# Kernel tuning notes

Measured on AMD Instinct MI355X. Metric: run time of the kernel, lower is better.

## Reference

```python
"""Hybrid decoder layer: parallel DSA-style indexer-selected sparse attention and
FoX-style forgetting attention over the same RMS-normalised input, merged by
per-channel sigmoid gates (Griffin-style) and one output projection, then a
SwiGLU FFN and a gated per-layer input embedding, then a final RMSNorm.

Inputs:  x (BATCH, SEQ, D_MODEL) f32, p (DEPTH, BATCH, SEQ, 256) f32,
         positions (BATCH, SEQ) int32, per-layer parameters stacked on DEPTH.
Output:  (BATCH, SEQ, D_MODEL).
"""
import jax
import jax.numpy as jnp
from jax import lax
import numpy as np

D_MODEL = 2048
BATCH = 2
SEQ = 4096
DEPTH = 1

HEAD_DIM = 128
HA = 8
HA_KV = 2
H_IDX = 16
D_IDX = 64
TOPK_MAX = 256
HB = 8
ROPE_THETA = 500000.0
ROT_A = HEAD_DIM // 4
ROT_IDX = D_IDX // 4
Q_BLOCK = 128
D_FF = -(-8 * D_MODEL // (3 * 256)) * 256
D_PLE = 256
EPS = 1e-6
NEG_INF = float('-inf')

SPLIT_SIZES = (
    HA * HEAD_DIM,
    HA_KV * HEAD_DIM,
    HA_KV * HEAD_DIM,
    H_IDX * D_IDX,
    D_IDX,
    H_IDX,
    HB * HEAD_DIM,
    HB * HEAD_DIM,
    HB * HEAD_DIM,
    HB,
    D_MODEL,
    D_MODEL,
)
N_IN = sum(SPLIT_SIZES)


def rmsnorm(x, g):
    xf = x.astype(jnp.float32)
    xf = xf * lax.rsqrt(jnp.mean(xf * xf, axis=-1, keepdims=True) + EPS)
    return (xf * g.astype(jnp.float32)).astype(x.dtype)


def partial_rope(x, pos, rot):
    half = rot // 2
    inv_freq = ROPE_THETA ** (-jnp.arange(half, dtype=jnp.float32) / half)
    ang = pos.astype(jnp.float32)[:, :, None] * inv_freq
    cos = jnp.cos(ang)[:, :, None, :]
    sin = jnp.sin(ang)[:, :, None, :]
    x1 = x[..., :half].astype(jnp.float32)
    x2 = x[..., half:rot].astype(jnp.float32)
    rotated = jnp.concatenate([x1 * cos - x2 * sin, x2 * cos + x1 * sin], axis=-1).astype(x.dtype)
    return jnp.concatenate([rotated, x[..., rot:]], axis=-1)


def to_blocks(a):
    b, t = a.shape[:2]
    return jnp.moveaxis(a.reshape(b, t // Q_BLOCK, Q_BLOCK, *a.shape[2:]), 1, 0)


def from_blocks(a):
    a = jnp.moveaxis(a, 0, 1)
    return a.reshape(a.shape[0], a.shape[1] * a.shape[2], *a.shape[3:])


def dsa_sparse_attention(q, k, v, q_idx, k_idx, w_idx, top_k):
    t_len = q.shape[1]
    group = HA // HA_KV
    scale = HEAD_DIM ** -0.5
    key_pos = jnp.arange(t_len)
    t_blocks = key_pos.reshape(t_len // Q_BLOCK, Q_BLOCK)
    gather = jax.vmap(lambda table, idx: table[idx])

    def block(args):
        qb, qib, wib, tb = args
        nb = qb.shape[0]
        dots = jnp.einsum('bqhd,bsd->bqhs', qib, k_idx).astype(jnp.float32)
        score = jnp.einsum('bqh,bqhs->bqs', wib.astype(jnp.float32), jax.nn.relu(dots))
        causal = key_pos[None, :] <= tb[:, None]
        score = jnp.where(causal[None], score, NEG_INF)
        _, sel = lax.top_k(score, top_k)
        valid = sel <= tb[None, :, None]
        k_sel = gather(k, sel)
        v_sel = gather(v, sel)
        qg = qb.reshape(nb, Q_BLOCK, HA_KV, group, HEAD_DIM)
        logits = jnp.einsum('bqngd,bqsnd->bqngs', qg, k_sel).astype(jnp.float32) * scale
        logits = jnp.where(valid[:, :, None, None, :], logits, NEG_INF)
        prob = jax.nn.softmax(logits, axis=-1).astype(v.dtype)
        out = jnp.einsum('bqngs,bqsnd->bqngd', prob, v_sel)
        return out.reshape(nb, Q_BLOCK, HA * HEAD_DIM)

    out = lax.map(block, (to_blocks(q), to_blocks(q_idx), to_blocks(w_idx), t_blocks))
    return from_blocks(out)


def forgetting_attention(q, k, v, log_fcum):
    t_len = q.shape[1]
    scale = HEAD_DIM ** -0.5
    key_pos = jnp.arange(t_len)
    t_blocks = key_pos.reshape(t_len // Q_BLOCK, Q_BLOCK)
    c_keys = jnp.swapaxes(log_fcum, 1, 2)

    def block(args):
        qb, cb, tb = args
        nb = qb.shape[0]
        logits = jnp.einsum('bqhd,bshd->bhqs', qb, k).astype(jnp.float32) * scale
        logits = logits + jnp.swapaxes(cb, 1, 2)[..., None] - c_keys[:, :, None, :]
        causal = key_pos[None, :] <= tb[:, None]
        logits = jnp.where(causal[None, None], logits, NEG_INF)
        prob = jax.nn.softmax(logits, axis=-1).astype(v.dtype)
        out = jnp.einsum('bhqs,bshd->bqhd', prob, v)
        return out.reshape(nb, Q_BLOCK, HB * HEAD_DIM)

    out = lax.map(block, (to_blocks(q), to_blocks(log_fcum), t_blocks))
    return from_blocks(out)


def setup_inputs(seed: int = 0) -> dict:
    key = jax.random.key(seed)
    ks = jax.random.split(key, 17)
    f32 = jnp.float32

    def normal(k, shape, fan_in):
        return jax.random.normal(k, shape, f32) * fan_in ** -0.5

    def gain(k, shape):
        return 1.0 + 0.05 * jax.random.normal(k, shape, f32)

    wa = HA * HEAD_DIM
    wb = HB * HEAD_DIM
    return {
        'x': jax.random.normal(ks[0], (BATCH, SEQ, D_MODEL), f32),
        'p': jax.random.normal(ks[1], (DEPTH, BATCH, SEQ, D_PLE), f32),
        'positions': jnp.broadcast_to(jnp.arange(SEQ, dtype=jnp.int32), (BATCH, SEQ)),
        'g_mix': gain(ks[2], (DEPTH, D_MODEL)),
        'w_in': normal(ks[3], (DEPTH, D_MODEL, N_IN), D_MODEL),
        'b_f': 1.0 + 0.5 * jax.random.normal(ks[4], (DEPTH, HB), f32),
        'w_o_a': normal(ks[5], (DEPTH, wa, D_MODEL), wa),
        'w_o_b': normal(ks[6], (DEPTH, wb, D_MODEL), wb),
        'w_out': normal(ks[7], (DEPTH, D_MODEL, D_MODEL), D_MODEL),
        'g_ffn': gain(ks[8], (DEPTH, D_MODEL)),
        'w_ffn_gate': normal(ks[9], (DEPTH, D_MODEL, D_FF), D_MODEL),
        'w_ffn_up': normal(ks[10], (DEPTH, D_MODEL, D_FF), D_MODEL),
        'w_ffn_down': normal(ks[11], (DEPTH, D_FF, D_MODEL), D_FF),
        'g_ple': gain(ks[12], (DEPTH, D_MODEL)),
        'w_ple_gate': normal(ks[13], (DEPTH, D_MODEL, D_MODEL), D_MODEL),
        'w_ple_proj': normal(ks[14], (DEPTH, D_PLE, D_MODEL), D_PLE),
        'g_final': gain(ks[15], (D_MODEL,)),
    }


def reference(x, p, positions, g_mix, w_in, b_f, w_o_a, w_o_b, w_out, g_ffn,
              w_ffn_gate, w_ffn_up, w_ffn_down, g_ple, w_ple_gate, w_ple_proj, g_final):
    b, t_len, _ = x.shape
    top_k = min(TOPK_MAX, t_len // 4)
    split_at = [int(s) for s in np.cumsum(SPLIT_SIZES)[:-1]]
    for i in range(DEPTH):
        h = rmsnorm(x, g_mix[i])
        proj = h @ w_in[i]
        (q_a, k_a, v_a, q_i, k_i, w_i, q_b, k_b, v_b, f_b, gate_a, gate_b) = jnp.split(proj, split_at, axis=-1)

        q_a = partial_rope(q_a.reshape(b, t_len, HA, HEAD_DIM), positions, ROT_A)
        k_a = partial_rope(k_a.reshape(b, t_len, HA_KV, HEAD_DIM), positions, ROT_A)
        v_a = v_a.reshape(b, t_len, HA_KV, HEAD_DIM)
        q_i = partial_rope(q_i.reshape(b, t_len, H_IDX, D_IDX), positions, ROT_IDX)
        k_i = partial_rope(k_i[:, :, None, :], positions, ROT_IDX)[:, :, 0, :]
        w_i = w_i * (H_IDX ** -0.5 * D_IDX ** -0.5)
        out_a = dsa_sparse_attention(q_a, k_a, v_a, q_i, k_i, w_i, top_k)

        log_f = jax.nn.log_sigmoid(f_b.astype(jnp.float32) + b_f[i].astype(jnp.float32))
        log_fcum = jnp.cumsum(log_f, axis=1)
        out_b = forgetting_attention(q_b.reshape(b, t_len, HB, HEAD_DIM),
                                     k_b.reshape(b, t_len, HB, HEAD_DIM),
                                     v_b.reshape(b, t_len, HB, HEAD_DIM), log_fcum)

        y_a = out_a @ w_o_a[i]
        y_b = out_b @ w_o_b[i]
        mixed = jax.nn.sigmoid(gate_a) * y_a + jax.nn.sigmoid(gate_b) * y_b
        x = x + mixed @ w_out[i]

        h = rmsnorm(x, g_ffn[i])
        x = x + (jax.nn.silu(h @ w_ffn_gate[i]) * (h @ w_ffn_up[i])) @ w_ffn_down[i]

        h = rmsnorm(x, g_ple[i])
        x = x + jax.nn.sigmoid(h @ w_ple_gate[i]) * (p[i] @ w_ple_proj[i])
    return rmsnorm(x, g_final)
```

## Files before the change

kernel.hip:

```cpp
#include <hip/hip_runtime.h>
#include <hip/hip_cooperative_groups.h>
#include <stdint.h>
#include <cstdio>

#define LAS __attribute__((address_space(3)))
typedef _Float16 h16;
typedef _Float16 h16x8 __attribute__((ext_vector_type(8)));
typedef _Float16 h16x4 __attribute__((ext_vector_type(4)));
typedef _Float16 h16x2 __attribute__((ext_vector_type(2)));
typedef float f32x4 __attribute__((ext_vector_type(4)));
typedef float f32x2 __attribute__((ext_vector_type(2)));
typedef unsigned u32x4 __attribute__((ext_vector_type(4)));
typedef unsigned u32x2 __attribute__((ext_vector_type(2)));
typedef unsigned long long u64;
__device__ __forceinline__ int lane_id() { int r; asm volatile("v_mbcnt_lo_u32_b32 %0, -1, 0\n\tv_mbcnt_hi_u32_b32 %0, -1, %0" : "=v"(r)); return r; }

constexpr int NBATCH = 2, T = 4096, MTOK = NBATCH * T, DM = 2048;
constexpr int HA = 8, HAKV = 2, HIDX = 16, DIDX = 64, HB = 8, HD = 128;
constexpr int N_IN = 9816, N_INP = 9984, DFF = 5632, DPLE = 256, TOPK = 256;
constexpr float EPS = 1e-6f;
constexpr float ATT_SCALE = 0.08838834764831845f;

constexpr size_t MiB = 1u << 20;
constexpr size_t WS_CTL = 0;
// ... 22 lines not shown
struct StaticOrder {
    int nM, nN, nwg, G, c;
    __host__ __device__ void init(int M, int N, int G_, int c_) { nM = M / BM; nN = N / BM; nwg = nM * nN; G = G_; c = c_; }
    __host__ __device__ bool next(int i, Unit& u) const {
        const long L = (long)i * G + c; if (L >= nwg) return false;
        int wgid = (int)L; { const int q = nwg / NXCD, r = nwg % NXCD, xcd = wgid % NXCD, off = wgid / NXCD; wgid = (xcd < r ? xcd * (q + 1) : r * (q + 1) + (xcd - r) * q) + off; }
        const int nig = WGM * nN, gid = wgid / nig, fm = gid * WGM, gsz = (nM - fm) < WGM ? (nM - fm) : WGM;
        u.pm = fm + ((wgid % nig) % gsz); u.pn = (wgid % nig) / gsz; return true;
    }
};
template <class Epi>
__device__ __forceinline__ void gemm_phase(LAS unsigned char* lds, const Gemm g, const StaticOrder& S, const Epi& E, int wv) {
    int tid = wv * 64 + lane_id(); asm volatile("" : "+v"(tid));
    const int wid = __builtin_amdgcn_readfirstlane(tid >> 6), lane = tid & 63, wr = wid >> 2, wc = wid & 3, fr = lane & 15, fq = lane >> 4;
    const int K = g.K, nt = K / BK;
    unsigned voffA[2], voffBp[2];
#pragma unroll
    for (int i = 0; i < 2; ++i) { int R, C; stage_rc(tid * 16 + i * 8192, R, C); voffA[i] = (unsigned)(R * K + C) * 2u; voffBp[i] = (unsigned)(((R & ~31) + perm32(R & 31)) * K + C) * 2u; }
    const size_t kstep = (size_t)(BK * 2);
    const size_t hstep = (size_t)HALF * K * 2;
    const size_t tstep = 2 * hstep;
    const unsigned ldsw = (unsigned)wid * 1024u;
    const int aoff = lds_byte(wr * 64 + fr, fq * 8), boff = lds_byte(wc * 32 + fr, fq * 8);
#define PG8_SA(b, h) (((b) * 2 + (h)) * HTB)
#define PG8_SB(b, h) ((4 + (b) * 2 + (h)) * HTB)
#define PG8_STAGE(bufoff, gbase) do { _Pragma("unroll") for (int _i = 0; _i < 2; ++_i) \
        __builtin_amdgcn_global_load_lds((const unsigned*)((const char*)(gbase) + voffA[_i]), (LAS unsigned*)(lds + (bufoff) + ldsw + _i * 8192), 16, 0, 0); } while (0)
#define PG8_STAGEB(bufoff, gbase, pf) do { _Pragma("unroll") for (int _i = 0; _i < 2; ++_i) \
        __builtin_amdgcn_global_load_lds((const unsigned*)((const char*)(gbase) + ((pf) ? voffBp[_i] : voffA[_i])), (LAS unsigned*)(lds + (bufoff) + ldsw + _i * 8192), 16, 0, 0); } while (0)
#define PG8_LDA(dst, b, h) do { _Pragma("unroll") for (int m = 0; m < 4; ++m) _Pragma("unroll") for (int k = 0; k < 2; ++k) dst[m][k] = *(const LAS h16x8*)(lds + PG8_SA(b, h) + aoff + m * 2048 + k * 1024); } while (0)
#define PG8_LDB(dst, b, h) do { _Pragma("unroll") for (int n = 0; n < 2; ++n) _Pragma("unroll") for (int k = 0; k < 2; ++k) dst[n][k] = *(const LAS h16x8*)(lds + PG8_SB(b, h) + boff + n * 2048 + k * 1024); } while (0)
#define PG8_MMA(ai, bj, At, Bt) do { __builtin_amdgcn_s_setprio(1); _Pragma("unroll") for (int m = 0; m < 4; ++m) _Pragma("unroll") for (int n = 0; n < 2; ++n) _Pragma("unroll") for (int k = 0; k < 2; ++k) \
        acc[ai][bj][m][n] = __builtin_amdgcn_mfma_f32_16x16x32_f16(Bt[n][k], At[m][k], acc[ai][bj][m][n], 0, 0, 0); __builtin_amdgcn_s_setprio(0); } while (0)
#define PG8_WAIT_V(n) asm volatile("s_waitcnt vmcnt(" #n ")" ::: "memory")
#define PG8_WAIT_L(n) asm volatile("s_waitcnt lgkmcnt(" #n ")" ::: "memory")
#define PG8_BAR __builtin_amdgcn_s_barrier()
#define PG8_SCHED __builtin_amdgcn_sched_barrier(0)
    Unit cur, nxt; int ui = 0;
    if (!S.next(0, cur)) return;
    f32x4 acc[2][2][4][2];
#pragma unroll
    for (int a = 0; a < 2; ++a)
#pragma unroll
        for (int b = 0; b < 2; ++b)
#pragma unroll
            for (int m = 0; m < 4; ++m)
#pragma unroll
                for (int n = 0; n < 2; ++n) acc[a][b][m][n] = (f32x4){0.f, 0.f, 0.f, 0.f};
    h16x8 At[4][2], B0[2][2], B1[2][2];
    const char* cA = (const char*)g.A + (size_t)cur.pm * tstep; const char* cB = (const char*)g.Bt + (size_t)cur.pn * tstep;
    bool pfc = Epi::perm(cur.pn);
    PG8_STAGEB(PG8_SB(0, 0), cB, pfc); PG8_STAGE(PG8_SA(0, 0), cA); PG8_STAGEB(PG8_SB(0, 1), cB + hstep, pfc); PG8_STAGE(PG8_SA(0, 1), cA + hstep);
    if (wr == 1) PG8_BAR;
    PG8_WAIT_V(4); PG8_BAR;
    PG8_STAGEB(PG8_SB(1, 0), cB + kstep, pfc); PG8_STAGE(PG8_SA(1, 0), cA + kstep); PG8_STAGEB(PG8_SB(1, 1), cB + hstep + kstep, pfc);
    PG8_WAIT_V(6); PG8_BAR;
    for (;;) {
        const bool has_next = S.next(ui + 1, nxt);
        const char* nA = has_next ? (const char*)g.A + (size_t)nxt.pm * tstep : cA; const char* nB = has_next ? (const char*)g.Bt + (size_t)nxt.pn * tstep : cB;
        const bool pfn = has_next ? Epi::perm(nxt.pn) : pfc;
        for (int t = 0; t < nt; t += 2) {
            const bool last = (t == nt - 2);
            const char* a1 = cA + (size_t)(t + 1) * kstep;
            const char* a2 = last ? nA : cA + (size_t)(t + 2) * kstep; const char* b2 = last ? nB : cB + (size_t)(t + 2) * kstep;
            const char* a3 = a2 + kstep; const char* b3 = b2 + kstep;
            const bool pf2 = last ? pfn : pfc;
            PG8_LDB(B0, 0, 0); PG8_SCHED; PG8_LDA(At, 0, 0); PG8_STAGE(PG8_SA(1, 1), a1 + hstep);
            PG8_WAIT_L(8); PG8_BAR; PG8_WAIT_L(0); PG8_MMA(0, 0, At, B0); PG8_BAR; PG8_SCHED;
            PG8_LDB(B1, 0, 1); PG8_STAGEB(PG8_SB(0, 0), b2, pf2);
            PG8_BAR; PG8_WAIT_L(0); PG8_MMA(0, 1, At, B1); PG8_BAR;
            PG8_LDA(At, 0, 1); PG8_STAGE(PG8_SA(0, 0), a2);
            PG8_BAR; PG8_WAIT_L(0); PG8_MMA(1, 0, At, B0); PG8_BAR; PG8_SCHED;
            PG8_STAGEB(PG8_SB(0, 1), b2 + hstep, pf2);
            PG8_WAIT_V(6); PG8_BAR; PG8_MMA(1, 1, At, B1); PG8_BAR;
            PG8_LDB(B0, 1, 0); PG8_SCHED; PG8_LDA(At, 1, 0); PG8_STAGE(PG8_SA(0, 1), a2 + hstep);
            PG8_WAIT_L(8); PG8_BAR; PG8_WAIT_L(0); PG8_MMA(0, 0, At, B0); PG8_BAR; PG8_SCHED;
            PG8_LDB(B1, 1, 1); PG8_STAGEB(PG8_SB(1, 0), b3, pf2);
            PG8_BAR; PG8_WAIT_L(0); PG8_MMA(0, 1, At, B1); PG8_BAR;
            PG8_LDA(At, 1, 1); PG8_STAGE(PG8_SA(1, 0), a3);
            PG8_BAR; PG8_WAIT_L(0); PG8_MMA(1, 0, At, B0); PG8_BAR; PG8_SCHED;
            PG8_STAGEB(PG8_SB(1, 1), b3 + hstep, pf2);
            PG8_WAIT_V(6); PG8_BAR; PG8_MMA(1, 1, At, B1); PG8_BAR;
        }
        E(acc, cur, wr, wc, fr, fq);
        if (!has_next) break;
#pragma unroll
        for (int a = 0; a < 2; ++a)
#pragma unroll
            for (int b = 0; b < 2; ++b)
#pragma unroll
                for (int m = 0; m < 4; ++m)
#pragma unroll
                    for (int n = 0; n < 2; ++n) acc[a][b][m][n] = (f32x4){0.f, 0.f, 0.f, 0.f};
        cur = nxt; cA = nA; cB = nB; pfc = pfn; ++ui;
    }
    PG8_WAIT_V(0);
    if (wr == 0) PG8_BAR;
    PG8_BAR;
#undef PG8_SA
#undef PG8_SB
#undef PG8_STAGE
#undef PG8_STAGEB
#undef PG8_LDA
#undef PG8_LDB
#undef PG8_MMA
#undef PG8_WAIT_V
#undef PG8_WAIT_L
#undef PG8_BAR
#undef PG8_SCHED
}
}
using pg8::Unit;
typedef f32x4 Acc[2][2][4][2];

__device__ __forceinline__ void st4h(h16* p, f32x4 v) { h16x4 o; o[0] = (h16)v[0]; o[1] = (h16)v[1]; o[2] = (h16)v[2]; o[3] = (h16)v[3]; *(h16x4*)p = o; }
__device__ __forceinline__ void st8h(h16* p, f32x4 a, f32x4 b) { h16x8 o; o[0] = (h16)a[0]; o[1] = (h16)a[1]; o[2] = (h16)a[2]; o[3] = (h16)a[3]; o[4] = (h16)b[0]; o[5] = (h16)b[1]; o[6] = (h16)b[2]; o[7] = (h16)b[3]; *(h16x8*)p = o; }
__device__ __forceinline__ void ld8h(const h16* p, f32x4& a, f32x4& b) { const h16x8 o = *(const h16x8*)p; a = (f32x4){(float)o[0], (float)o[1], (float)o[2], (float)o[3]}; b = (f32x4){(float)o[4], (float)o[5], (float)o[6], (float)o[7]}; }
__device__ __forceinline__ f32x4 ld4h(const h16* p) { const h16x4 o = *(const h16x4*)p; return (f32x4){(float)o[0], (float)o[1], (float)o[2], (float)o[3]}; }
__device__ __forceinline__ float sigmoidf_(float x) { return __builtin_amdgcn_rcpf(1.0f + __expf(-x)); }
__device__ __forceinline__ float logsigmoidf_(float z) { return fminf(z, 0.f) - __logf(1.0f + __expf(-fabsf(z))); }
__device__ __forceinline__ float wave_sum(float v) {
#pragma unroll
    for (int o = 1; o < 64; o <<= 1) v += __shfl_xor(v, o);
    return v;
}

struct EpiInProj {
    static __device__ __forceinline__ bool perm(int pn) { return pn == 5 || pn >= 11; }
    unsigned char* ws; const float* b_f;
    __device__ __forceinline__ void operator()(const Acc& acc, const Unit& u, int wr, int wc, int fr, int fq) const {
        const int pn = u.pn, row0 = u.pm * 256 + wr * 64 + fr;
        const float* ROPE = (const float*)(ws + WS_ROPE);
#pragma unroll
        for (int ai = 0; ai < 2; ++ai)
#pragma unroll
            for (int m = 0; m < 4; ++m) {
                const int row = row0 + ai * 128 + m * 16, b = row >> 12, t = row & 4095;
                const float* rp = ROPE + (size_t)row * 48;
#pragma unroll
                for (int bj = 0; bj < 2; ++bj) {
                    f32x4 v0 = acc[ai][bj][m][0], v1 = acc[ai][bj][m][1];
                    const int d0 = 32 * wc + 4 * fq;
                    const int d8 = 32 * wc + 8 * fq;
                    if (pn < 6) {
                        size_t off;
                        if (pn < 4) off = WS_QA + (((size_t)(b * HA + pn * 2 + bj) * T + t) * HD) * 2;
                        else off = (pn == 4 ? WS_KA : WS_VA) + (((size_t)(b * HAKV + bj) * T + t) * HD) * 2;
                        h16* dst = (h16*)(ws + off);
                        if (pn < 5 && wc == 0) {
                            const f32x4 c = *(const f32x4*)(rp + 4 * fq), s = *(const f32x4*)(rp + 16 + 4 * fq);
                            const f32x4 y0 = v0 * c - v1 * s, y1 = v1 * c + v0 * s; v0 = y0; v1 = y1;
                        }
                        if (pn == 5) st8h(dst + d8, v0, v1); else { st4h(dst + d0, v0); st4h(dst + d0 + 16, v1); }
                    } else if (pn < 11) {
                        const bool is_q = pn < 10;
                        if (is_q || bj == 0) {
                            if (is_q || wc < 2) {
                                const int dd = 32 * (wc & 1) + 4 * fq;
                                const size_t off = is_q ? WS_QI + ((size_t)row * 1024 + ((pn - 6) * 4 + 2 * bj + (wc >> 1)) * 64) * 2 : WS_KI + ((size_t)row * 64) * 2;
                                h16* dst = (h16*)(ws + off);
                                if ((wc & 1) == 0) {
                                    f32x4 pr;
#pragma unroll
                                    for (int j = 0; j < 4; ++j) pr[j] = __shfl_xor(v0[j], 32);
                                    const f32x4 c = *(const f32x4*)(rp + 32 + 4 * (fq & 1)), s = *(const f32x4*)(rp + 40 + 4 * (fq & 1));
                                    v0 = (fq < 2) ? (v0 * c - pr * s) : (v0 * c + pr * s);
                                }
                                st4h(dst + dd, v0); st4h(dst + dd + 16, v1);
                            } else if (wc == 2) {
                                *(f32x4*)((float*)(ws + WS_WI) + (size_t)row * 16 + 4 * fq) = v0 * 0.03125f;
                                if (fq < 2) { const f32x4 bf = *(const f32x4*)(b_f + 4 * fq); f32x4 o;
#pragma unroll
                                    for (int j = 0; j < 4; ++j) o[j] = logsigmoidf_(v1[j] + bf[j]);
                                    *(f32x4*)((float*)(ws + WS_LOGF) + (size_t)row * 8 + 4 * fq) = o; }
                            }
                        }
                    } else if (pn < 23) {
                        const int q = pn - 11, which = q >> 2, head = (q & 3) * 2 + bj;
                        h16* dst = (h16*)(ws + WS_QB + (size_t)which * (WS_KB - WS_QB)) + ((size_t)(b * HB + head) * T + t) * HD;
                        st8h(dst + d8, v0, v1);
                    } else {
                        const int q = pn - 23; const int col = (q & 7) * 256 + 128 * bj + d8;
                        h16* base = (h16*)(ws + WS_SIGA + (size_t)(q >> 3) * (WS_SIGB - WS_SIGA));
#pragma unroll
                        for (int j = 0; j < 4; ++j) { v0[j] = sigmoidf_(v0[j]); v1[j] = sigmoidf_(v1[j]); }
                        st8h(base + (size_t)row * DM + col, v0, v1);
                    }
                }
            }
    }
};
static_assert(WS_VB - WS_KB == WS_KB - WS_QB, "QB/KB/VB equally spaced");
template <bool FIRST> struct EpiGate {
    static __device__ __forceinline__ bool perm(int) { return true; }
    const h16* SIG; h16* MIXED;
    __device__ __forceinline__ void operator()(const Acc& acc, const Unit& u, int wr, int wc, int fr, int fq) const {
        const int row0 = u.pm * 256 + wr * 64 + fr, col0 = u.pn * 256 + 32 * wc + 8 * fq;
#pragma unroll
        for (int ai = 0; ai < 2; ++ai)
#pragma unroll
            for (int m = 0; m < 4; ++m)
#pragma unroll
                for (int bj = 0; bj < 2; ++bj) { const size_t off = (size_t)(row0 + ai * 128 + m * 16) * DM + col0 + bj * 128;
                    f32x4 s0, s1; ld8h(SIG + off, s0, s1); f32x4 v0 = s0 * acc[ai][bj][m][0], v1 = s1 * acc[ai][bj][m][1];
                    if (!FIRST) { f32x4 m0, m1; ld8h(MIXED + off, m0, m1); v0 += m0; v1 += m1; }
                    st8h(MIXED + off, v0, v1); }
    }
};
__device__ __forceinline__ float sumsq4(f32x4 v) { return (v[0] * v[0] + v[1] * v[1]) + (v[2] * v[2] + v[3] * v[3]); }
template <bool BASE_F32> struct EpiResidNorm {
    static __device__ __forceinline__ bool perm(int) { return true; }
    const float* BASE; h16* XH; float* RS;
    __device__ __forceinline__ void operator()(const Acc& acc, const Unit& u, int wr, int wc, int fr, int fq) const {
        const int row0 = u.pm * 256 + wr * 64 + fr, col0 = u.pn * 256 + 32 * wc + 8 * fq;
#pragma unroll
        for (int ai = 0; ai < 2; ++ai)
#pragma unroll
            for (int m = 0; m < 4; ++m) { const int row = row0 + ai * 128 + m * 16; float ss = 0.f;
#pragma unroll
                for (int bj = 0; bj < 2; ++bj) { const size_t off = (size_t)row * DM + col0 + bj * 128;
                    f32x4 b0, b1; if (BASE_F32) { b0 = *(const f32x4*)(BASE + off); b1 = *(const f32x4*)(BASE + off + 4); } else ld8h(XH + off, b0, b1);
                    const f32x4 v0 = b0 + acc[ai][bj][m][0], v1 = b1 + acc[ai][bj][m][1]; st8h(XH + off, v0, v1); ss += sumsq4(v0) + sumsq4(v1); }
                ss += __shfl_xor(ss, 16); ss += __shfl_xor(ss, 32);
                if (fq == 0) atomicAdd(RS + row, ss); }
    }
};
struct EpiSwiGLU {
    static __device__ __forceinline__ bool perm(int) { return false; }
    h16* ACT; const float* RS;
    __device__ __forceinline__ void operator()(const Acc& acc, const Unit& u, int wr, int wc, int fr, int fq) const {
        const int row0 = u.pm * 256 + wr * 64 + fr;
#pragma unroll
        for (int ai = 0; ai < 2; ++ai)
#pragma unroll
            for (int m = 0; m < 4; ++m) { const int row = row0 + ai * 128 + m * 16; const float r = __builtin_amdgcn_rsqf(RS[row] * (1.0f / DM) + EPS);
#pragma unroll
                for (int bj = 0; bj < 2; ++bj) { const f32x4 g = acc[ai][bj][m][0] * r, uu = acc[ai][bj][m][1] * r; f32x4 o;
#pragma unroll
                    for (int j = 0; j < 4; ++j) o[j] = g[j] * sigmoidf_(g[j]) * uu[j];
                    st4h(ACT + (size_t)row * DFF + 16 * (u.pn * 8 + bj * 4 + wc) + 4 * fq, o); } }
    }
};
struct EpiStoreH {
    static __device__ __forceinline__ bool perm(int) { return true; }
    h16* O; int ldc;
    __device__ __forceinline__ void operator()(const Acc& acc, const Unit& u, int wr, int wc, int fr, int fq) const {
        const int row0 = u.pm * 256 + wr * 64 + fr, col0 = u.pn * 256 + 32 * wc + 8 * fq;
#pragma unroll
        for (int ai = 0; ai < 2; ++ai)
#pragma unroll
            for (int m = 0; m < 4; ++m)
#pragma unroll
                for (int bj = 0; bj < 2; ++bj) st8h(O + (size_t)(row0 + ai * 128 + m * 16) * ldc + col0 + bj * 128, acc[ai][bj][m][0], acc[ai][bj][m][1]);
    }
};
struct EpiPLE {
    static __device__ __forceinline__ bool perm(int) { return true; }
    const h16* PP; const h16* XI; h16* XO; const float* RSIN; float* RSOUT;
    __device__ __forceinline__ void operator()(const Acc& acc, const Unit& u, int wr, int wc, int fr, int fq) const {
        const int row0 = u.pm * 256 + wr * 64 + fr, col0 = u.pn * 256 + 32 * wc + 8 * fq;
#pragma unroll
        for (int ai = 0; ai < 2; ++ai)
#pragma unroll
            for (int m = 0; m < 4; ++m) { const int row = row0 + ai * 128 + m * 16; const float r = __builtin_amdgcn_rsqf(RSIN[row] * (1.0f / DM) + EPS); float ss = 0.f;
#pragma unroll
                for (int bj = 0; bj < 2; ++bj) { const size_t off = (size_t)row * DM + col0 + bj * 128;
                    const f32x4 a0 = acc[ai][bj][m][0] * r, a1 = acc[ai][bj][m][1] * r; f32x4 p0, p1, x0, x1; ld8h(PP + off, p0, p1); ld8h(XI + off, x0, x1);
#pragma unroll
                    for (int j = 0; j < 4; ++j) { x0[j] += sigmoidf_(a0[j]) * p0[j]; x1[j] += sigmoidf_(a1[j]) * p1[j]; }
                    st8h(XO + off, x0, x1); ss += sumsq4(x0) + sumsq4(x1); }
                ss += __shfl_xor(ss, 16); ss += __shfl_xor(ss, 32);
                if (fq == 0) atomicAdd(RSOUT + row, ss); }
    }
};

__device__ __forceinline__ int map_in(int p) {
    if (p < 2560) return p;
    if (p < 2816) { const int c = p - 2560; if (c < 64) return 2560 + c; if (c < 80) return 2624 + (c - 64); if (c < 88) return 5712 + (c - 80); return -1; }
    const int q = p - 2816; if (q < 3072) return 2640 + q; return 5720 + (q - 3072);
}
template <int MODE>
__device__ __forceinline__ const float* tr_src(const float* W0, const float* W1, int Nsrc, int n) {
    if (MODE == 0) return n < Nsrc ? W0 + n : nullptr;
    if (MODE == 1) { const int c = map_in(n); return c >= 0 ? W0 + c : nullptr; }
    return (((n >> 4) & 1) ? W1 : W0) + 16 * (n >> 5) + (n & 15);
}
template <int MODE>
__device__ __forceinline__ void ph_transpose(const float* W0, const float* W1, const float* gk, int K, int Nsrc, h16* WT, int Nphys, LAS float* scr, int gw, int NGW, int lane) {
    const int nblk = Nphys / 32, nitems = (K / 64) * nblk;
    const int lr = lane >> 3, lc = (lane & 7) * 4;
    f32x4 cur[8], nxt[8];
    int item = gw;
    if (item < nitems) { const int kb = item / nblk, nb = item % nblk; const float* src = tr_src<MODE>(W0, W1, Nsrc, 32 * nb + lc);
#pragma unroll
        for (int i = 0; i < 8; ++i) cur[i] = src ? *(const f32x4*)(src + (size_t)(64 * kb + lr + 8 * i) * Nsrc) : (f32x4){0.f, 0.f, 0.f, 0.f}; }
    for (; item < nitems; item += NGW) {
        const int kb = item / nblk, nb = item % nblk, k0 = 64 * kb, n0 = 32 * nb;
        const int itn = item + NGW;
        if (itn < nitems) { const int kbn = itn / nblk, nbn = itn % nblk; const float* src = tr_src<MODE>(W0, W1, Nsrc, 32 * nbn + lc);
#pragma unroll
            for (int i = 0; i < 8; ++i) nxt[i] = src ? *(const f32x4*)(src + (size_t)(64 * kbn + lr + 8 * i) * Nsrc) : (f32x4){0.f, 0.f, 0.f, 0.f}; }
#pragma unroll
        for (int i = 0; i < 8; ++i) { LAS float* d = scr + (lr + 8 * i) * 33 + lc; const float gg = gk ? gk[k0 + lr + 8 * i] : 1.0f; d[0] = cur[i][0] * gg; d[1] = cur[i][1] * gg; d[2] = cur[i][2] * gg; d[3] = cur[i][3] * gg; }
        __builtin_amdgcn_wave_barrier(); asm volatile("s_waitcnt lgkmcnt(0)" ::: "memory");
        const int c = lane & 7;
#pragma unroll
        for (int j = 0; j < 4; ++j) { const int nn = (lane >> 3) + 8 * j; const LAS float* sp = scr + (8 * c) * 33 + nn;
            h16x8 o;
#pragma unroll
            for (int e = 0; e < 8; ++e) o[e] = (h16)sp[e * 33];
            *(h16x8*)(WT + (size_t)(n0 + nn) * K + k0 + 8 * c) = o; }
        __builtin_amdgcn_wave_barrier(); asm volatile("s_waitcnt lgkmcnt(0)" ::: "memory");
#pragma unroll
        for (int i = 0; i < 8; ++i) cur[i] = nxt[i];
    }
}
__device__ __forceinline__ void sincos_f32arg(float ang, float& sn, float& cs) {
    const double a = (double)ang;
    const double rev = a * 0.15915494309189535;
    const double fr = rev - __builtin_rint(rev);
    const double q4 = fr * 4.0; const double qi = __builtin_rint(q4); const int qq = ((int)qi) & 3;
    const double r = (q4 - qi) * 1.5707963267948966;
    const double r2 = r * r;
    const double s = r * (1.0 + r2 * (-1.0 / 6 + r2 * (1.0 / 120 + r2 * (-1.0 / 5040 + r2 * (1.0 / 362880 + r2 * (-1.0 / 39916800))))));
    const double c = 1.0 + r2 * (-0.5 + r2 * (1.0 / 24 + r2 * (-1.0 / 720 + r2 * (1.0 / 40320 + r2 * (-1.0 / 3628800 + r2 * (1.0 / 479001600))))));
    double so, co;
    if (qq == 0) { so = s; co = c; } else if (qq == 1) { so = c; co = -s; } else if (qq == 2) { so = -s; co = -c; } else { so = -c; co = s; }
    sn = (float)so; cs = (float)co;
}
__device__ __forceinline__ void ph_rope(const int* pos, float* ROPE, int gtid, int NGT) {
    for (int idx = gtid; idx < MTOK * 24; idx += NGT) {
        const int tok = idx / 24, i = idx % 24, k = i < 16 ? i : 2 * (i - 16);
        float f = 0x1.000000p+0f;
        f = k == 1 ? 0x1.c2ef76p-2f : f; f = k == 2 ? 0x1.8d275ep-3f : f; f = k == 3 ? 0x1.5dc95ap-4f : f; f = k == 4 ? 0x1.341190p-5f : f; f = k == 5 ? 0x1.0f5384p-6f : f;
        f = k == 6 ? 0x1.ddee9cp-8f : f; f = k == 7 ? 0x1.a4ee3ep-9f : f; f = k == 8 ? 0x1.72ba44p-10f : f; f = k == 9 ? 0x1.468318p-11f : f; f = k == 10 ? 0x1.1f91f0p-12f : f;
        f = k == 11 ? 0x1.fa8b84p-14f : f; f = k == 12 ? 0x1.be218ap-15f : f; f = k == 13 ? 0x1.88ec22p-16f : f; f = k == 14 ? 0x1.5a0f50p-17f : f; f = k == 15 ? 0x1.30c94ep-18f : f;
        const float ang = (float)pos[tok] * f;
        float sn, cs; sincos_f32arg(ang, sn, cs);
        float* rp = ROPE + (size_t)tok * 48;
        if (i < 16) { rp[i] = cs; rp[16 + i] = sn; } else { rp[32 + (i - 16)] = cs; rp[40 + (i - 16)] = sn; }
    }
}
template <bool TO_F32>
__device__ __forceinline__ void ph_rmsnorm(const float* X, const float* g, h16* OUTH, float* OUTF, int gw, int NGW, int lane) {
    for (int row = gw; row < MTOK; row += NGW) {
        const f32x4* xr = (const f32x4*)(X + (size_t)row * DM) + lane;
        f32x4 v[8]; float s = 0.f;
#pragma unroll
        for (int j = 0; j < 8; ++j) { v[j] = xr[64 * j]; s += (v[j][0] * v[j][0] + v[j][1] * v[j][1]) + (v[j][2] * v[j][2] + v[j][3] * v[j][3]); }
        const float r = 1.0f / sqrtf(wave_sum(s) * (1.0f / DM) + EPS);
#pragma unroll
        for (int j = 0; j < 8; ++j) { const f32x4 gg = *((const f32x4*)g + lane + 64 * j); const f32x4 o = v[j] * r * gg;
            if (TO_F32) *((f32x4*)(OUTF + (size_t)row * DM) + lane + 64 * j) = o; else st4h(OUTH + (size_t)row * DM + 4 * (lane + 64 * j), o); }
    }
}
// ... 448 lines not shown
__device__ __forceinline__ void run_item(int item, unsigned char* ws, char* lds, int wv) {
    const int bh = (item >> 3) & 15, x = item & 7;
    Seam S;
    BlockRef cur = make_ref(MIXB, ws, bh, x);
    prime(cur, lds, S, wv);
#pragma unroll 1
    for (int pass = 0; pass < 2; ++pass) {
        const BlockRef nxt = make_ref(MIXB, ws, bh, 15 - x);
        block<MIXB>(cur, nxt, lds, S, wv);
        cur = nxt;
    }
}
}


#define XB_TMO      128
#define XB_XCNT(j)  (256  + 64 * (j))
#define XB_XSUB(j)  (1280 + 64 * (j))
#define XB_XGEN(j)  (2304 + 64 * (j))
#define XB_TOP      3328
#define XB_TOPGEN   3392
#define XCD_BAR_WORDS 3456
#define XB_SPIN_CAP (1u << 24)
__device__ __forceinline__ unsigned xb_ld(unsigned* p)              { return __hip_atomic_load(p, __ATOMIC_RELAXED, __HIP_MEMORY_SCOPE_AGENT); }
__device__ __forceinline__ unsigned xb_add(unsigned* p, unsigned v) { return __hip_atomic_fetch_add(p, v, __ATOMIC_RELAXED, __HIP_MEMORY_SCOPE_AGENT); }
__device__ __forceinline__ unsigned xb_xcc_id() { return (unsigned)__builtin_amdgcn_s_getreg((3 << 11) | 20) & 0xFu; }
#define XB_SPIN(cond, bar) do { unsigned _sp = 0; while (cond) { __builtin_amdgcn_s_sleep(1); \
    if ((++_sp & 255u) == 0u) { if (xb_ld(&(bar)[XB_TMO])) break; if (_sp > XB_SPIN_CAP) { atomicAdd(&(bar)[XB_TMO], 1u); break; } } } } while (0)
struct XcdBarrier { unsigned* bar; unsigned x; volatile LAS unsigned* st; };
__device__ __forceinline__ XcdBarrier xcd_barrier_post(unsigned* bar, volatile LAS unsigned* st, int wv) {
    XcdBarrier b; b.bar = bar; b.x = xb_xcc_id(); b.st = st;
    if (wv == 0 && lane_id() == 0) (void)xb_add(&bar[XB_XCNT(b.x)], 1u);
    return b;
}
__device__ __forceinline__ void xcd_barrier_complete(unsigned* bar, unsigned x, unsigned& nloc, unsigned& nx) {
    const unsigned G = gridDim.x * gridDim.y * gridDim.z;
    unsigned sum, cnt, mine, sp = 0u;
    for (;;) {
        sum = 0u; cnt = 0u; mine = 0u;
#pragma unroll
        for (unsigned j = 0; j < 16; ++j) { const unsigned c = xb_ld(&bar[XB_XCNT(j)]); sum += c; cnt += (c > 0u) ? 1u : 0u; mine = (j == x) ? c : mine; }
        if (sum == G) break;
        __builtin_amdgcn_s_sleep(1);
        if ((++sp & 255u) == 0u) { if (xb_ld(&bar[XB_TMO])) break; if (sp > XB_SPIN_CAP) { atomicAdd(&bar[XB_TMO], 1u); break; } }
    }
    nloc = mine > 0u ? mine : 1u; nx = cnt > 0u ? cnt : 1u;
}
__device__ __forceinline__ void xcd_barrier(const XcdBarrier& b, int wv) {
    asm volatile("s_waitcnt vmcnt(0)" ::: "memory");
    __syncthreads();
    if (wv == 0 && lane_id() == 0) {
        unsigned* bar = b.bar;
        __builtin_amdgcn_s_waitcnt(0);
        unsigned nloc = b.st[0], nx = b.st[1];
        if (nloc == 0u) { xcd_barrier_complete(bar, b.x, nloc, nx); b.st[0] = nloc; b.st[1] = nx; }
        const unsigned old = xb_add(&bar[XB_XSUB(b.x)], 1u);
        const unsigned gen = old / nloc;
        if (old + 1u == (gen + 1u) * nloc) {
            __builtin_amdgcn_fence(__ATOMIC_RELEASE, "agent");
            asm volatile("s_waitcnt vmcnt(0)" ::: "memory");
            const unsigned og = xb_add(&bar[XB_TOP], 1u);
            const unsigned tg = og / nx;
            if (og + 1u == (tg + 1u) * nx) xb_add(&bar[XB_TOPGEN], 1u);
            else XB_SPIN(xb_ld(&bar[XB_TOPGEN]) == tg, bar);
            __builtin_amdgcn_fence(__ATOMIC_ACQUIRE, "agent");
            xb_add(&bar[XB_XGEN(b.x)], 1u);
            asm volatile("s_waitcnt vmcnt(0)" ::: "memory");
        } else {
            XB_SPIN(xb_ld(&bar[XB_XGEN(b.x)]) == gen, bar);
            __builtin_amdgcn_fence(__ATOMIC_ACQUIRE, "agent");
            asm volatile("s_waitcnt vmcnt(0)" ::: "memory");
        }
    }
    __syncthreads();
}

namespace cg = cooperative_groups;
#ifndef PROBE_DUP
#define PROBE_DUP 0
#endif
#define REP(k) for (int rep_ = 0; rep_ < (((PROBE_DUP) >> (k)) & 1) + 1; ++rep_)
constexpr int LDS_BYTES = pg8::STAGE_BYTES + 256;
constexpr int CW_QUEUE = 2048;
constexpr int CW_BAR = 4096;
struct Params { const float* in[17]; float* out; unsigned char* ws; };
template <class Epi>
__device__ __forceinline__ void run_gemm(LAS unsigned char* lds, const h16* A, const h16* Bt, int M, int N, int K, const Epi& e, int wv) {
    pg8::Gemm g{A, Bt, M, N, K}; pg8::StaticOrder S; S.init(M, N, (int)gridDim.x, (int)blockIdx.x);
    pg8::gemm_phase<Epi>(lds, g, S, e, wv);
}
__global__ void __launch_bounds__(512, 2) mega_fwd(Params P) {
    extern __shared__ __attribute__((aligned(16))) unsigned char lds_raw[];
    LAS unsigned char* lds = (LAS unsigned char*)lds_raw;
    const int wv = __builtin_amdgcn_readfirstlane(threadIdx.x >> 6);
    volatile LAS unsigned* bst = (volatile LAS unsigned*)(lds + pg8::STAGE_BYTES);
    if (wv == 0 && lane_id() < 2) bst[lane_id()] = 0u;
    __syncthreads();
    const XcdBarrier xbar = xcd_barrier_post((unsigned*)(P.ws + WS_CTL) + CW_BAR, bst, wv);
#define GRID_BAR() xcd_barrier(xbar, wv)
#define IDS() int lane = lane_id(); asm volatile("" : "+v"(lane)); const int wave = wv, tid = wave * 64 + lane, gw = blockIdx.x * 8 + wave, NGW = gridDim.x * 8; (void)tid; (void)gw; (void)NGW
    const float* x = P.in[0]; const float* p = P.in[1]; const int* pos = (const int*)P.in[2];
    const float* g_mix = P.in[3]; const float* w_in = P.in[4]; const float* b_f = P.in[5];
    const float* w_o_a = P.in[6]; const float* w_o_b = P.in[7]; const float* w_out = P.in[8];
    const float* g_ffn = P.in[9]; const float* w_g = P.in[10]; const float* w_u = P.in[11]; const float* w_d = P.in[12];
    const float* g_ple = P.in[13]; const float* w_pg = P.in[14]; const float* w_pp = P.in[15]; const float* g_final = P.in[16];
    unsigned char* ws = P.ws; float* out = P.out;
    float* RS = (float*)(ws + WS_RS); float* ROPE = (float*)(ws + WS_ROPE); float* CB = (float*)(ws + WS_CB); float* LOGF = (float*)(ws + WS_LOGF); u64* MASK = (u64*)(ws + WS_MASK);
    h16* WIN = (h16*)(ws + WS_WIN); h16* WOA = (h16*)(ws + WS_WOA); h16* WOB = (h16*)(ws + WS_WOB); h16* WOUT = (h16*)(ws + WS_WOUT);
    h16* WGU = (h16*)(ws + WS_WGU); h16* WDN = (h16*)(ws + WS_WDN); h16* WPG = (h16*)(ws + WS_WPG); h16* WPP = (h16*)(ws + WS_WPP);
    h16* QI = (h16*)(ws + WS_QI); h16* KI = (h16*)(ws + WS_KI); float* WI = (float*)(ws + WS_WI);
    h16* SIGA = (h16*)(ws + WS_SIGA); h16* SIGB = (h16*)(ws + WS_SIGB);
    h16* OUTA = (h16*)(ws + WS_OUTA); h16* OUTB = (h16*)(ws + WS_OUTB); h16* P16 = (h16*)(ws + WS_P16);
    h16* X3H = (h16*)(ws + WS_SIGA);
    h16* MIXED = (h16*)(ws + WS_MIXED); h16* H2 = (h16*)(ws + WS_H2); h16* ACT = (h16*)(ws + WS_ACT); h16* PP = (h16*)(ws + WS_PP);
    h16* H1 = (h16*)P.out;

    REP(0) { IDS(); LAS float* scr = (LAS float*)(lds + wave * 8448);
      ph_transpose<1>(w_in, nullptr, nullptr, DM, N_IN, WIN, N_INP, scr, gw, NGW, lane);
      ph_transpose<2>(w_g, w_u, g_ffn, DM, DFF, WGU, 2 * DFF, scr, gw, NGW, lane);
      ph_rope(pos, ROPE, blockIdx.x * 512 + tid, gridDim.x * 512);
      for (int i = blockIdx.x * 512 + tid; i < 3 * MTOK; i += gridDim.x * 512) RS[i] = 0.f;
      ph_rmsnorm<false>(x, g_mix, H1, nullptr, gw, NGW, lane);
    }
    GRID_BAR();
    REP(1) { EpiInProj e{ws, b_f}; run_gemm(lds, H1, WIN, MTOK, N_INP, DM, e, wv); }
    { const int fi = ((MTOK / 256) * (N_INP / 256)) % (int)gridDim.x;
    if ((int)blockIdx.x >= fi) { IDS(); (void)tid; (void)gw; (void)NGW; LAS float* scr = (LAS float*)(lds + wave * 8448); const int qw = ((int)blockIdx.x - fi) * 8 + wave, nq = ((int)gridDim.x - fi) * 8;
      ph_transpose<0>(w_o_a, nullptr, nullptr, 1024, DM, WOA, DM, scr, qw, nq, lane);
      ph_transpose<0>(w_o_b, nullptr, nullptr, 1024, DM, WOB, DM, scr, qw, nq, lane);
      ph_transpose<0>(w_out, nullptr, nullptr, DM, DM, WOUT, DM, scr, qw, nq, lane); } }
    GRID_BAR();
    REP(2) { IDS();
      if (gw >= NGW - 16) ph_cumsum(LOGF, CB, NGW - 1 - gw, lane);
      for (int it = blockIdx.x; it < 256; it += gridDim.x) { const int bb = it & 1, gi = it >> 1;
#pragma unroll 1
          for (int pass = 0; pass < 2; ++pass) idx::run_group(ws, (char*)lds_raw, (unsigned*)out + (size_t)blockIdx.x * 16 * T, bb, pass ? 255 - gi : gi, wv); }
      for (int i = blockIdx.x * 512 + tid; i < MTOK * DPLE / 4; i += gridDim.x * 512) st4h(P16 + 4 * (size_t)i, *((const f32x4*)p + i));
    }
    GRID_BAR();
    REP(3) for (int it = blockIdx.x; it < 256; it += gridDim.x) {
        const int item = (it & 7) * 32 + (it >> 3);
        if (item < 128) att::run_item<false>(item, ws, (char*)lds_raw, wv); else att::run_item<true>(item, ws, (char*)lds_raw, wv);
    }
    GRID_BAR();
    REP(4) { { EpiGate<true> e{SIGA, MIXED}; run_gemm(lds, OUTA, WOA, MTOK, DM, 1024, e, wv); }
    { EpiGate<false> e{SIGB, MIXED}; run_gemm(lds, OUTB, WOB, MTOK, DM, 1024, e, wv); } }
    GRID_BAR();
    REP(5) { EpiResidNorm<true> e{x, H2, RS}; run_gemm(lds, MIXED, WOUT, MTOK, DM, DM, e, wv); }
    GRID_BAR();
    REP(6) { EpiSwiGLU e{ACT, RS}; run_gemm(lds, H2, WGU, MTOK, 2 * DFF, DM, e, wv); }
    { const int fi = ((MTOK / 256) * (2 * DFF / 256)) % (int)gridDim.x;
    if ((int)blockIdx.x >= fi) { IDS(); (void)tid; (void)gw; (void)NGW; LAS float* scr = (LAS float*)(lds + wave * 8448); const int qw = ((int)blockIdx.x - fi) * 8 + wave, nq = ((int)gridDim.x - fi) * 8;
      ph_transpose<0>(w_d, nullptr, nullptr, DFF, DM, WDN, DM, scr, qw, nq, lane);
      ph_transpose<0>(w_pg, nullptr, g_ple, DM, DM, WPG, DM, scr, qw, nq, lane);
      ph_transpose<0>(w_pp, nullptr, nullptr, DPLE, DM, WPP, DM, scr, qw, nq, lane); } }
    GRID_BAR();
    { EpiResidNorm<false> e{nullptr, H2, RS + MTOK}; run_gemm(lds, ACT, WDN, MTOK, DM, DFF, e, wv); }
    GRID_BAR();
    { EpiStoreH e{PP, DM}; run_gemm(lds, P16, WPP, MTOK, DM, DPLE, e, wv); }
    { EpiPLE e{PP, H2, X3H, RS + MTOK, RS + 2 * MTOK}; run_gemm(lds, H2, WPG, MTOK, DM, DM, e, wv); }
    GRID_BAR();
    { IDS(); ph_final(X3H, out, g_final, RS + 2 * MTOK, gw, NGW, lane); }
#undef IDS
#undef GRID_BAR
}

extern "C" void kernel_launch(void* const* d_in, const int* in_sizes, int n_in, void* d_out, int out_size, void* d_ws, size_t ws_size, hipStream_t stream) {
    if (n_in != 17 || out_size != MTOK * DM || ws_size < WS_END) { fprintf(stderr, "kernel_launch: unexpected shapes / workspace (%d inputs, out %d, ws %zu)\n", n_in, out_size, ws_size); return; }
    static int grid_blocks = 0;
    if (!grid_blocks) {
        int dev = 0, cus = 0, per_cu = 0;
        (void)hipGetDevice(&dev);
        (void)hipDeviceGetAttribute(&cus, hipDeviceAttributeMultiprocessorCount, dev);
        (void)hipFuncSetAttribute((const void*)mega_fwd, hipFuncAttributeMaxDynamicSharedMemorySize, LDS_BYTES);
        (void)hipOccupancyMaxActiveBlocksPerMultiprocessor(&per_cu, (const void*)mega_fwd, 512, LDS_BYTES);
        if (per_cu < 1) { fprintf(stderr, "kernel_launch: occupancy query says %d blocks per CU\n", per_cu); per_cu = 1; }
        if (per_cu > 1) per_cu = 1;
        grid_blocks = cus * per_cu;
    }
    (void)hipMemsetAsync((char*)d_ws + WS_CTL, 0, 64 * 1024, stream);
    Params prm{};
    for (int i = 0; i < 17; ++i) prm.in[i] = (const float*)d_in[i];
    prm.out = (float*)d_out; prm.ws = (unsigned char*)d_ws;
    void* args[] = {&prm};
    hipError_t e = hipLaunchCooperativeKernel((const void*)mega_fwd, dim3(grid_blocks), dim3(512), args, LDS_BYTES, stream);
    if (e != hipSuccess) fprintf(stderr, "cooperative launch failed: %s (grid %d)\n", hipGetErrorString(e), grid_blocks);
}
```

Before: 1.466 ms.

## Fuse final RMSNorm into PLE gate GEMM epilogue via per-panel counters

When the grid has exactly one block per 256x256 output tile of the last GEMM, the PLE gate GEMM epilogue now applies the gated update and accumulates row sum-of-squares. Each block then bumps a per-row-panel counter and spins until all 8 column tiles (64 waves) of that panel are done. It then applies the final RMSNorm from registers and writes the f32 output directly. This drops the X3H fp16 intermediate write and read-back, one grid-wide barrier, and the separate final-norm phase. The cost is a spin-wait between the blocks of each panel, and the path only works if every block is co-resident; otherwise the old path runs.

```diff
diff --git a/kernel.hip b/kernel.hip
--- a/kernel.hip
+++ b/kernel.hip
@@ -128,7 +128,7 @@
             PG8_STAGEB(PG8_SB(1, 1), b3 + hstep, pf2);
             PG8_WAIT_V(6); PG8_BAR; PG8_MMA(1, 1, At, B1); PG8_BAR;
         }
-        E(acc, cur, wr, wc, fr, fq);
+        if constexpr (!Epi::AFTER_DRAIN) E(acc, cur, wr, wc, fr, fq);
         if (!has_next) break;
 #pragma unroll
         for (int a = 0; a < 2; ++a)
@@ -143,6 +143,7 @@
     PG8_WAIT_V(0);
     if (wr == 0) PG8_BAR;
     PG8_BAR;
+    if constexpr (Epi::AFTER_DRAIN) E.fused(acc, cur, wr, wc, fr, fq, lane);
 #undef PG8_SA
 #undef PG8_SB
 #undef PG8_STAGE
@@ -172,6 +173,7 @@
 }
 
 struct EpiInProj {
+    static constexpr bool AFTER_DRAIN = false;
     static __device__ __forceinline__ bool perm(int pn) { return pn == 5 || pn >= 11; }
     unsigned char* ws; const float* b_f;
     __device__ __forceinline__ void operator()(const Acc& acc, const Unit& u, int wr, int wc, int fr, int fq) const {
@@ -238,6 +240,7 @@
 };
 static_assert(WS_VB - WS_KB == WS_KB - WS_QB, "QB/KB/VB equally spaced");
 template <bool FIRST> struct EpiGate {
+    static constexpr bool AFTER_DRAIN = false;
     static __device__ __forceinline__ bool perm(int) { return true; }
     const h16* SIG; h16* MIXED;
     __device__ __forceinline__ void operator()(const Acc& acc, const Unit& u, int wr, int wc, int fr, int fq) const {
@@ -255,6 +258,7 @@
 };
 __device__ __forceinline__ float sumsq4(f32x4 v) { return (v[0] * v[0] + v[1] * v[1]) + (v[2] * v[2] + v[3] * v[3]); }
 template <bool BASE_F32> struct EpiResidNorm {
+    static constexpr bool AFTER_DRAIN = false;
     static __device__ __forceinline__ bool perm(int) { return true; }
     const float* BASE; h16* XH; float* RS;
     __device__ __forceinline__ void operator()(const Acc& acc, const Unit& u, int wr, int wc, int fr, int fq) const {
@@ -272,6 +276,7 @@
     }
 };
 struct EpiSwiGLU {
+    static constexpr bool AFTER_DRAIN = false;
     static __device__ __forceinline__ bool perm(int) { return false; }
     h16* ACT; const float* RS;
     __device__ __forceinline__ void operator()(const Acc& acc, const Unit& u, int wr, int wc, int fr, int fq) const {
@@ -288,6 +293,7 @@
     }
 };
 struct EpiStoreH {
+    static constexpr bool AFTER_DRAIN = false;
     static __device__ __forceinline__ bool perm(int) { return true; }
     h16* O; int ldc;
     __device__ __forceinline__ void operator()(const Acc& acc, const Unit& u, int wr, int wc, int fr, int fq) const {
@@ -301,6 +307,7 @@
     }
 };
 struct EpiPLE {
+    static constexpr bool AFTER_DRAIN = false;
     static __device__ __forceinline__ bool perm(int) { return true; }
     const h16* PP; const h16* XI; h16* XO; const float* RSIN; float* RSOUT;
     __device__ __forceinline__ void operator()(const Acc& acc, const Unit& u, int wr, int wc, int fr, int fq) const {
@@ -317,6 +324,42 @@
                     st8h(XO + off, x0, x1); ss += sumsq4(x0) + sumsq4(x1); }
                 ss += __shfl_xor(ss, 16); ss += __shfl_xor(ss, 32);
                 if (fq == 0) atomicAdd(RSOUT + row, ss); }
+    }
+};
+
+struct EpiPLEFinal {
+    static constexpr bool AFTER_DRAIN = true;
+    static __device__ __forceinline__ bool perm(int) { return true; }
+    const h16* PP; const h16* XI; float* OUT; const float* RSIN; float* RSOUT; const float* gfin; unsigned* cnt;
+    __device__ __forceinline__ void operator()(const Acc&, const Unit&, int, int, int, int) const {}
+    __device__ __forceinline__ void fused(Acc& acc, const Unit& u, int wr, int wc, int fr, int fq, int lane) const {
+        const int row0 = u.pm * 256 + wr * 64 + fr, col0 = u.pn * 256 + 32 * wc + 8 * fq;
+#pragma unroll
+        for (int ai = 0; ai < 2; ++ai)
+#pragma unroll
+            for (int m = 0; m < 4; ++m) { const int row = row0 + ai * 128 + m * 16; const float r = __builtin_amdgcn_rsqf(RSIN[row] * (1.0f / DM) + EPS); float ss = 0.f;
+#pragma unroll
+                for (int bj = 0; bj < 2; ++bj) { const size_t off = (size_t)row * DM + col0 + bj * 128;
+                    const f32x4 a0 = acc[ai][bj][m][0] * r, a1 = acc[ai][bj][m][1] * r; f32x4 p0, p1, x0, x1; ld8h(PP + off, p0, p1); ld8h(XI + off, x0, x1);
+#pragma unroll
+                    for (int j = 0; j < 4; ++j) { x0[j] += sigmoidf_(a0[j]) * p0[j]; x1[j] += sigmoidf_(a1[j]) * p1[j]; }
+                    acc[ai][bj][m][0] = x0; acc[ai][bj][m][1] = x1; ss += sumsq4(x0) + sumsq4(x1); }
+                ss += __shfl_xor(ss, 16); ss += __shfl_xor(ss, 32);
+                if (fq == 0) atomicAdd(RSOUT + row, ss); }
+        asm volatile("s_waitcnt vmcnt(0)" ::: "memory");
+        unsigned* c = cnt + 64 * u.pm;
+        if (lane == 0) __hip_atomic_fetch_add(c, 1u, __ATOMIC_RELAXED, __HIP_MEMORY_SCOPE_AGENT);
+        { unsigned spins = 0;
+          while ((unsigned)__builtin_amdgcn_readfirstlane((int)__hip_atomic_load(c, __ATOMIC_RELAXED, __HIP_MEMORY_SCOPE_AGENT)) < 64u) { __builtin_amdgcn_s_sleep(2); if (++spins > (1u << 22)) break; } }
+#pragma unroll
+        for (int ai = 0; ai < 2; ++ai)
+#pragma unroll
+            for (int m = 0; m < 4; ++m) { const int row = row0 + ai * 128 + m * 16;
+                const float r = __builtin_amdgcn_rsqf(__hip_atomic_load(RSOUT + row, __ATOMIC_RELAXED, __HIP_MEMORY_SCOPE_AGENT) * (1.0f / DM) + EPS);
+#pragma unroll
+                for (int bj = 0; bj < 2; ++bj) { const size_t off = (size_t)row * DM + col0 + bj * 128;
+                    const f32x4 g0 = *(const f32x4*)(gfin + col0 + bj * 128), g1 = *(const f32x4*)(gfin + col0 + bj * 128 + 4);
+                    *(f32x4*)(OUT + off) = acc[ai][bj][m][0] * r * g0; *(f32x4*)(OUT + off + 4) = acc[ai][bj][m][1] * r * g1; } }
     }
 };
 
@@ -931,6 +974,7 @@
 #define REP(k) for (int rep_ = 0; rep_ < (((PROBE_DUP) >> (k)) & 1) + 1; ++rep_)
 constexpr int LDS_BYTES = pg8::STAGE_BYTES + 256;
 constexpr int CW_QUEUE = 2048;
+constexpr int CW_PANEL = 8192;
 constexpr int CW_BAR = 4096;
 struct Params { const float* in[17]; float* out; unsigned char* ws; };
 template <class Epi>
@@ -1007,9 +1051,13 @@
     { EpiResidNorm<false> e{nullptr, H2, RS + MTOK}; run_gemm(lds, ACT, WDN, MTOK, DM, DFF, e, wv); }
     GRID_BAR();
     { EpiStoreH e{PP, DM}; run_gemm(lds, P16, WPP, MTOK, DM, DPLE, e, wv); }
-    { EpiPLE e{PP, H2, X3H, RS + MTOK, RS + 2 * MTOK}; run_gemm(lds, H2, WPG, MTOK, DM, DM, e, wv); }
-    GRID_BAR();
-    { IDS(); ph_final(X3H, out, g_final, RS + 2 * MTOK, gw, NGW, lane); }
+    if (gridDim.x == (MTOK / 256) * (DM / 256)) {
+        EpiPLEFinal e{PP, H2, out, RS + MTOK, RS + 2 * MTOK, g_final, (unsigned*)(ws + WS_CTL) + CW_PANEL}; run_gemm(lds, H2, WPG, MTOK, DM, DM, e, wv);
+    } else {
+        { EpiPLE e{PP, H2, X3H, RS + MTOK, RS + 2 * MTOK}; run_gemm(lds, H2, WPG, MTOK, DM, DM, e, wv); }
+        GRID_BAR();
+        { IDS(); ph_final(X3H, out, g_final, RS + 2 * MTOK, gw, NGW, lane); }
+    }
 #undef IDS
 #undef GRID_BAR
 }
```

After: 1.451 ms. About the same (-1.0%).
